# Performance work log

Measured on AMD Instinct MI355X. Metric: run time of the kernel, lower is better.

The kernel has to match this reference:

```python
import jax, jax.numpy as jnp
from jax import lax
import numpy as np

D_MODEL = 1024
BATCH = 8
SEQ = 2048
DEPTH = 4
DEC_BATCH = 128
DEC_SEQ = 8
PAST_LEN = 16384

N_MIXERS = 2
EXPAND = 2
D_INNER = EXPAND * D_MODEL
HEAD_DIM = 64
N_HEADS = D_INNER // HEAD_DIM
N_GROUPS = 8
HEADS_PER_GROUP = N_HEADS // N_GROUPS
D_STATE = 128
CONV_WIDTH = 4
CONV_DIM = D_INNER + 2 * N_GROUPS * D_STATE
D_IN_PROJ = 2 * D_INNER + 2 * N_GROUPS * D_STATE + N_HEADS
CHUNK = 128
POOL_WIDTH = EXPAND * D_MODEL
POOL_WINDOWS = (2, 4, 8, 16)
N_POOL_GROUPS = len(POOL_WINDOWS)
POOL_GROUP_DIM = POOL_WIDTH // N_POOL_GROUPS
POOL_STATE = max(POOL_WINDOWS) - 1
N_SSD_LAYERS = (DEPTH + 1) // 2
N_POOL_LAYERS = DEPTH // 2
EPS = 1e-6


def rmsnorm(x, g):
    xf = x.astype(jnp.float32)
    return xf * lax.rsqrt(jnp.mean(xf * xf, axis=-1, keepdims=True) + EPS) * g.astype(jnp.float32)


def ssd_scan(x, dt, A, B, C, h0):
    b, L, H, P = x.shape
    T = min(CHUNK, L)
    nc = L // T
    G, R, N = N_GROUPS, HEADS_PER_GROUP, D_STATE
    x = x.reshape(b, nc, T, G, R, P)
    dt = dt.reshape(b, nc, T, G, R)
    B = B.reshape(b, nc, T, G, N)
    C = C.reshape(b, nc, T, G, N)
    acum = jnp.cumsum(dt * A.reshape(G, R), axis=2)
    seg = acum[:, :, :, None] - acum[:, :, None, :]
    mask = jnp.tril(jnp.ones((T, T), dtype=bool))[:, :, None, None]
    decay = jnp.where(mask, jnp.exp(jnp.where(mask, seg, 0.0)), 0.0)
    CB = jnp.einsum('bctgn,bcsgn->bctsg', C, B)
    xdt = x * dt[..., None]
    y_intra = jnp.einsum('bctsgr,bcsgrp->bctgrp', CB[..., None] * decay, xdt)
    decay_end = jnp.exp(acum[:, :, -1:] - acum)
    chunk_states = jnp.einsum('bctgn,bctgr,bctgrp->bcgrpn', B, decay_end, xdt)
    chunk_decay = jnp.exp(acum[:, :, -1])

    def step(h, inp):
        s, d = inp
        return d[..., None, None] * h + s, h

    h_final, h_prev = lax.scan(step, h0.reshape(b, G, R, P, N),
                               (jnp.moveaxis(chunk_states, 1, 0), jnp.moveaxis(chunk_decay, 1, 0)))
    h_prev = jnp.moveaxis(h_prev, 0, 1)
    y_inter = jnp.einsum('bctgn,bctgr,bcgrpn->bctgrp', C, jnp.exp(acum), h_prev)
    y = (y_intra + y_inter).reshape(b, L, H, P)
    return y, h_final.reshape(b, H, P, N)


def ssd_branch(h, conv_prev, ssm_prev, w_in, conv_w, conv_b, dt_bias, a_log, d_skip, norm_g, w_out):
    b, L, _ = h.shape
    zxbcdt = h @ w_in
    z = zxbcdt[..., :D_INNER]
    xbc = zxbcdt[..., D_INNER:D_INNER + CONV_DIM].astype(jnp.float32)
    dt_raw = zxbcdt[..., D_INNER + CONV_DIM:].astype(jnp.float32)
    xp = jnp.concatenate([conv_prev.astype(jnp.float32), xbc], axis=1)
    conv = conv_b.astype(jnp.float32) + sum(xp[:, k:k + L] * conv_w[k].astype(jnp.float32)
                                            for k in range(CONV_WIDTH))
    new_conv = xp[:, -(CONV_WIDTH - 1):]
    xbc_act = jax.nn.silu(conv)
    xs = xbc_act[..., :D_INNER].reshape(b, L, N_HEADS, HEAD_DIM)
    Bm = xbc_act[..., D_INNER:D_INNER + N_GROUPS * D_STATE].reshape(b, L, N_GROUPS, D_STATE)
    Cm = xbc_act[..., D_INNER + N_GROUPS * D_STATE:].reshape(b, L, N_GROUPS, D_STATE)
    dt = jax.nn.softplus(dt_raw + dt_bias.astype(jnp.float32))
    A = -jnp.exp(a_log.astype(jnp.float32))
    y, new_ssm = ssd_scan(xs, dt, A, Bm, Cm, ssm_prev.astype(jnp.float32))
    y = (y + d_skip.astype(jnp.float32)[:, None] * xs).reshape(b, L, D_INNER)
    gated = (y * jax.nn.silu(z.astype(jnp.float32))).reshape(b, L, N_GROUPS, D_INNER // N_GROUPS)
    gated = gated * lax.rsqrt(jnp.mean(gated * gated, axis=-1, keepdims=True) + EPS)
    gated = gated.reshape(b, L, D_INNER) * norm_g.astype(jnp.float32)
    return gated.astype(h.dtype) @ w_out, new_conv, new_ssm


def pool_branch(h, pool_prev, start_pos, w_in, w_group, ch_scale, w_out):
    b, L, _ = h.shape
    uz = h @ w_in
    u = uz[..., :POOL_WIDTH].astype(jnp.float32)
    z = uz[..., POOL_WIDTH:].astype(jnp.float32)
    up = jnp.concatenate([pool_prev.astype(jnp.float32), u], axis=1)
    cs = jnp.concatenate([jnp.zeros((b, 1, POOL_WIDTH), jnp.float32), jnp.cumsum(up, axis=1)], axis=1)
    off = POOL_STATE + 1
    pos = start_pos + jnp.arange(L)
    groups = []
    for g, w in enumerate(POOL_WINDOWS):
        sl = slice(g * POOL_GROUP_DIM, (g + 1) * POOL_GROUP_DIM)
        win_sum = cs[:, off:off + L, sl] - cs[:, off - w:off - w + L, sl]
        cnt = jnp.minimum(w, pos + 1).astype(jnp.float32)[None, :, None]
        groups.append(win_sum / cnt - u[..., sl])
    pooled = jnp.stack(groups, axis=2)
    mixed = jnp.einsum('blgc,gcd->blgd', pooled, w_group.astype(jnp.float32)).reshape(b, L, POOL_WIDTH)
    mixed = mixed * ch_scale.astype(jnp.float32) * jax.nn.silu(z)
    return mixed.astype(h.dtype) @ w_out, up[:, -POOL_STATE:]


def trunk(x, c, start_pos, ssm_in, conv_in, pool_in, ada_w, ada_b, norm_g,
          ssd_w_in, ssd_conv_w, ssd_conv_b, ssd_dt_bias, ssd_a_log, ssd_d, ssd_norm_g, ssd_w_out,
          pool_w_in, pool_w_group, pool_scale, pool_w_out, final_norm_g):
    new_ssm, new_conv, new_pool = [], [], []
    sc = jax.nn.silu(c.astype(jnp.float32))
    for i in range(DEPTH):
        mod = sc @ ada_w[i].astype(jnp.float32) + ada_b[i].astype(jnp.float32)
        shift, scale, gate = jnp.split(mod, 3, axis=-1)
        hn = (rmsnorm(x, norm_g[i]) * (1.0 + scale[:, None]) + shift[:, None]).astype(x.dtype)
        j = i // N_MIXERS
        if i % N_MIXERS == 0:
            out, cv, st = ssd_branch(hn, conv_in[j], ssm_in[j], ssd_w_in[j], ssd_conv_w[j], ssd_conv_b[j],
                                     ssd_dt_bias[j], ssd_a_log[j], ssd_d[j], ssd_norm_g[j], ssd_w_out[j])
            new_conv.append(cv)
            new_ssm.append(st)
        else:
            out, ps = pool_branch(hn, pool_in[j], start_pos, pool_w_in[j], pool_w_group[j],
                                  pool_scale[j], pool_w_out[j])
            new_pool.append(ps)
        x = (x.astype(jnp.float32) + (1.0 + gate[:, None]) * out.astype(jnp.float32)).astype(x.dtype)
    y = rmsnorm(x, final_norm_g).astype(x.dtype)
    return y, jnp.stack(new_ssm), jnp.stack(new_conv), jnp.stack(new_pool)


def setup_inputs(seed: int = 0) -> dict:
    key = jax.random.key(seed)
    ks = jax.random.split(key, 24)
    nrm = lambda k, shape, s: jax.random.normal(k, shape, jnp.float32) * s
    dt0 = jnp.exp(jax.random.uniform(ks[10], (N_SSD_LAYERS, N_HEADS), jnp.float32,
                                     np.log(1e-3), np.log(1e-1)))
    return {
        "x_prompt": nrm(ks[0], (BATCH, SEQ, D_MODEL), 1.0),
        "x_sample": nrm(ks[1], (DEC_BATCH, DEC_SEQ, D_MODEL), 1.0),
        "state_ssm": nrm(ks[2], (N_SSD_LAYERS, DEC_BATCH, N_HEADS, HEAD_DIM, D_STATE), 0.1),
        "state_conv": nrm(ks[3], (N_SSD_LAYERS, DEC_BATCH, CONV_WIDTH - 1, CONV_DIM), 1.0),
        "state_pool": nrm(ks[4], (N_POOL_LAYERS, DEC_BATCH, POOL_STATE, POOL_WIDTH), 1.0),
        "c_prompt": nrm(ks[5], (BATCH, D_MODEL), 1.0),
        "c_sample": nrm(ks[6], (DEC_BATCH, D_MODEL), 1.0),
        "ada_w": nrm(ks[7], (DEPTH, D_MODEL, 3 * D_MODEL), 0.1 * D_MODEL ** -0.5),
        "ada_b": nrm(ks[8], (DEPTH, 3 * D_MODEL), 0.02),
        "norm_g": 1.0 + nrm(ks[9], (DEPTH, D_MODEL), 0.02),
        "ssd_w_in": nrm(ks[11], (N_SSD_LAYERS, D_MODEL, D_IN_PROJ), D_MODEL ** -0.5),
        "ssd_conv_w": nrm(ks[12], (N_SSD_LAYERS, CONV_WIDTH, CONV_DIM), CONV_WIDTH ** -0.5),
        "ssd_conv_b": nrm(ks[13], (N_SSD_LAYERS, CONV_DIM), 0.02),
        "ssd_dt_bias": dt0 + jnp.log(-jnp.expm1(-dt0)),
        "ssd_a_log": jnp.log(jax.random.uniform(ks[14], (N_SSD_LAYERS, N_HEADS), jnp.float32, 1.0, 16.0)),
        "ssd_d": 1.0 + nrm(ks[15], (N_SSD_LAYERS, N_HEADS), 0.02),
        "ssd_norm_g": 1.0 + nrm(ks[16], (N_SSD_LAYERS, D_INNER), 0.02),
        "ssd_w_out": nrm(ks[17], (N_SSD_LAYERS, D_INNER, D_MODEL), D_INNER ** -0.5),
        "pool_w_in": nrm(ks[18], (N_POOL_LAYERS, D_MODEL, 2 * POOL_WIDTH), D_MODEL ** -0.5),
        "pool_w_group": nrm(ks[19], (N_POOL_LAYERS, N_POOL_GROUPS, POOL_GROUP_DIM, POOL_GROUP_DIM), POOL_GROUP_DIM ** -0.5),
        "pool_scale": 1.0 + nrm(ks[20], (N_POOL_LAYERS, POOL_WIDTH), 0.1),
        "pool_w_out": nrm(ks[21], (N_POOL_LAYERS, POOL_WIDTH, D_MODEL), POOL_WIDTH ** -0.5),
        "final_norm_g": 1.0 + nrm(ks[22], (D_MODEL,), 0.02),
    }


def reference(x_prompt, x_sample, state_ssm, state_conv, state_pool, c_prompt, c_sample,
              ada_w, ada_b, norm_g, ssd_w_in, ssd_conv_w, ssd_conv_b, ssd_dt_bias, ssd_a_log, ssd_d,
              ssd_norm_g, ssd_w_out, pool_w_in, pool_w_group, pool_scale, pool_w_out, final_norm_g):
    weights = (ada_w, ada_b, norm_g, ssd_w_in, ssd_conv_w, ssd_conv_b, ssd_dt_bias, ssd_a_log, ssd_d,
               ssd_norm_g, ssd_w_out, pool_w_in, pool_w_group, pool_scale, pool_w_out, final_norm_g)
    b = x_prompt.shape[0]
    ssm0 = jnp.zeros((N_SSD_LAYERS, b, N_HEADS, HEAD_DIM, D_STATE), jnp.float32)
    conv0 = jnp.zeros((N_SSD_LAYERS, b, CONV_WIDTH - 1, CONV_DIM), jnp.float32)
    pool0 = jnp.zeros((N_POOL_LAYERS, b, POOL_STATE, POOL_WIDTH), jnp.float32)
    y_prompt, ssm_p, conv_p, pool_p = trunk(x_prompt, c_prompt, 0, ssm0, conv0, pool0, *weights)
    y_sample, ssm_s, conv_s, pool_s = trunk(x_sample, c_sample, PAST_LEN, state_ssm, state_conv,
                                            state_pool, *weights)
    return (y_prompt, y_sample, ssm_p, conv_p, pool_p, ssm_s, conv_s, pool_s)
```

## Files before the change

### kernel.hip

```cpp
#include <hip/hip_runtime.h>
#include <hip/hip_cooperative_groups.h>
#include <cstdio>
namespace cg = cooperative_groups;

#ifndef REP_PROMPT
#define REP_PROMPT 1
#endif
#define LAS __attribute__((address_space(3)))
typedef unsigned short bf16_t;
typedef short bf16x8 __attribute__((ext_vector_type(8)));
typedef float f32x4 __attribute__((ext_vector_type(4)));
typedef float f32x16 __attribute__((ext_vector_type(16)));
typedef unsigned u32x4 __attribute__((ext_vector_type(4)));
typedef unsigned u32x2 __attribute__((ext_vector_type(2)));
typedef float f32x2 __attribute__((ext_vector_type(2)));

constexpr int MP = 16384, MT = 17408, DM = 1024;
constexpr int ZXW = 6144;
constexpr size_t O_SSM_P = 17825792, O_CONV_P = 22020096, O_POOL_P = 22216704, O_SSM_S = 22708224, O_CONV_S = 89817088, O_POOL_S = 92962816;

constexpr size_t WS_WT_SSD_IN = 0;
constexpr size_t WS_WT_SSD_OUT = WS_WT_SSD_IN + 2ull * 6400 * 1024 * 2;
constexpr size_t WS_WT_POOL_IN = WS_WT_SSD_OUT + 2ull * 1024 * 2048 * 2;
constexpr size_t WS_WT_POOL_G = WS_WT_POOL_IN + 2ull * 4096 * 1024 * 2;
// ... 584 lines not shown
}

constexpr int RS = 272;
constexpr int L_XT = 0, L_BN = 17408, L_BT = 52224, L_CN = 87040, L_HB = 121856, L_SM = 139264, L_CW = 141312;
__device__ __forceinline__ int xt_addr(int pr, int t) { return L_XT + pr * RS + ((((t >> 3) ^ (pr >> 1)) & 15) << 4) + (t & 7) * 2; }
__device__ __forceinline__ int bt_addr(int n, int t) { return L_BT + n * RS + ((((t >> 3) ^ (n >> 3)) & 15) << 4) + (t & 7) * 2; }
__device__ __forceinline__ f32x16 mfma32(bf16x8 a, bf16x8 b, f32x16 c) { return __builtin_amdgcn_mfma_f32_32x32x16_bf16(a, b, c, 0, 0, 0); }

#define OPQ(x) asm volatile("" : "+v"(x))
__device__ void ssd_prompt_item(const Params& p, int j, int b, int h, LAS unsigned char* lds) {
    const int tid0 = otid(), wid = __builtin_amdgcn_readfirstlane(tid0 >> 6), g = h >> 2;
    const char* zxc = (const char*)(p.ws + WS_ZX);
    const char* dtc = (const char*)(p.ws + WS_DTRAW);
    char* ygc = (char*)(p.ws + WS_YG);
    const int rowbase = b * 2048;
    LAS float* sm_acum = (LAS float*)(lds + L_SM);
    LAS float* sm_dt = sm_acum + 128;
    LAS float* sm_w = sm_acum + 256;
    LAS float* sm_ea = sm_acum + 384;
    LAS float* cw = (LAS float*)(lds + L_CW);
    const float Ah = -__expf(p.in[14][j * 32 + h]), Dh = p.in[15][j * 32 + h], dtb = p.in[13][j * 32 + h];
    const bool roleB = wid < 4;
    const int qq = wid >> 1, tt = qq ^ (qq >> 1), pt = wid & 1, hp = wid & 1, hn = wid >> 1;

    __syncthreads();
    if (tid0 < 320) {
        const int ch = tid0 < 64 ? h * 64 + tid0 : (tid0 < 192 ? 2048 + g * 128 + (tid0 - 64) : 3072 + g * 128 + (tid0 - 192));
#pragma unroll
        for (int k = 0; k < 4; ++k) cw[k * 320 + tid0] = p.in[11][((size_t)j * 4 + k) * 4096 + ch];
        cw[4 * 320 + tid0] = p.in[12][(size_t)j * 4096 + ch];
    }
    for (int i = tid0; i < 17408 / 4; i += 512) *(LAS unsigned*)(lds + L_HB + i * 4) = 0u;

    u32x4 rawBC[11]; unsigned rawX[11]; float dtp0 = 0.f, dtp1 = 0.f;
    auto prefetch = [&](int t0) {
        int tid = tid0; OPQ(tid);
        const int bt_ = tid & 255, tqb = bt_ >> 4, cg8 = bt_ & 15, tqx = tid >> 5, cp = tid & 31, lane = tid & 63;
        const int colBC = (roleB ? 4096 : 5120) + g * 128 + cg8 * 8, colX = 2048 + h * 64 + cp * 2;
        const int rB = t0 + tqb * 8 - 3, rX = t0 + tqx * 8 - 3;
        const unsigned oB = (unsigned)((rowbase + rB) * ZXW + colBC) * 2u, oX = (unsigned)((rowbase + rX) * ZXW + colX) * 2u;
#pragma unroll
        for (int i = 0; i < 11; ++i) {
            rawBC[i] = (rB + i >= 0) ? *(const u32x4*)(zxc + (oB + (unsigned)i * 12288u)) : (u32x4){0u, 0u, 0u, 0u};
            rawX[i] = (rX + i >= 0) ? *(const unsigned*)(zxc + (oX + (unsigned)i * 12288u)) : 0u;
        }
        if (wid == 0) { const unsigned od = (unsigned)((rowbase + t0 + 2 * lane) * 32 + h) * 4u; dtp0 = *(const float*)(dtc + od); dtp1 = *(const float*)(dtc + (od + 128u)); }
    };
    prefetch(0);

    f32x16 hacc;
#pragma unroll
    for (int i = 0; i < 16; ++i) hacc[i] = 0.f;

#pragma unroll 1
    for (int c = 0; c < 16; ++c) {
        const int t0 = c * 128;
        if (wid == 0) {
            int lane = tid0 & 63; OPQ(lane);
            const float d0 = softplus_f(dtp0 + dtb), d1 = softplus_f(dtp1 + dtb);
            const float a0 = d0 * Ah, a1 = a0 + d1 * Ah;
            float sc = a1;
#pragma unroll
            for (int o = 1; o < 64; o <<= 1) { const float v = __shfl_up(sc, o); if (lane >= o) sc += v; }
            const float c1 = sc, c0 = sc - a1 + a0;
            const float last = __shfl(sc, 63);
            sm_acum[2 * lane] = c0; sm_acum[2 * lane + 1] = c1;
            sm_dt[2 * lane] = d0; sm_dt[2 * lane + 1] = d1;
            sm_w[2 * lane] = __expf(last - c0) * d0; sm_w[2 * lane + 1] = __expf(last - c1) * d1;
            sm_ea[2 * lane] = __expf(c0); sm_ea[2 * lane + 1] = __expf(c1);
        }
        __syncthreads();
        {
            int tid = tid0; OPQ(tid);
            const int bt_ = tid & 255, tqb = bt_ >> 4, cg8 = bt_ & 15;
            const int lcBC = (roleB ? 64 : 192) + cg8 * 8;
            const f32x4 wv0 = *(const LAS f32x4*)(sm_w + tqb * 8), wv1 = *(const LAS f32x4*)(sm_w + tqb * 8 + 4);
            const float wt[8] = {wv0.x, wv0.y, wv0.z, wv0.w, wv1.x, wv1.y, wv1.z, wv1.w};
            const int natbase = (roleB ? L_BN : L_CN) + (tqb * 8) * RS + cg8 * 16;
#pragma unroll
            for (int half = 0; half < 2; ++half) {
                u32x2 nat[8]; u32x4 tr[4];
#pragma unroll
                for (int ipp = 0; ipp < 2; ++ipp) {
                    const int ip = half * 2 + ipp;
                    const float k0a = cw[0 * 320 + lcBC + 2 * ip], k0b = cw[0 * 320 + lcBC + 2 * ip + 1];
                    const float k1a = cw[1 * 320 + lcBC + 2 * ip], k1b = cw[1 * 320 + lcBC + 2 * ip + 1];
                    const float k2a = cw[2 * 320 + lcBC + 2 * ip], k2b = cw[2 * 320 + lcBC + 2 * ip + 1];
                    const float k3a = cw[3 * 320 + lcBC + 2 * ip], k3b = cw[3 * 320 + lcBC + 2 * ip + 1];
                    const float bba = cw[4 * 320 + lcBC + 2 * ip], bbb = cw[4 * 320 + lcBC + 2 * ip + 1];
                    f32x2 rr[11];
#pragma unroll
                    for (int i = 0; i < 11; ++i) { const unsigned v = rawBC[i][ip]; rr[i] = (f32x2){bf_lo(v), bf_hi(v)}; }
                    const f32x2 K0 = {k0a, k0b}, K1 = {k1a, k1b}, K2 = {k2a, k2b}, K3 = {k3a, k3b}, BB = {bba, bbb};
                    float va[8], vb[8];
#pragma unroll
                    for (int t = 0; t < 8; ++t) {
                        const f32x2 v = silu2(BB + K0 * rr[t] + K1 * rr[t + 1] + K2 * rr[t + 2] + K3 * rr[t + 3]);
                        va[t] = v.x; vb[t] = v.y;
                        nat[t][ipp] = cvt_pk_bf16(v.x, v.y);
                    }
                    if (roleB) {
#pragma unroll
                        for (int tp = 0; tp < 4; ++tp) {
                            tr[2 * ipp][tp] = cvt_pk_bf16(va[2 * tp] * wt[2 * tp], va[2 * tp + 1] * wt[2 * tp + 1]);
                            tr[2 * ipp + 1][tp] = cvt_pk_bf16(vb[2 * tp] * wt[2 * tp], vb[2 * tp + 1] * wt[2 * tp + 1]);
                        }
                    }
                }
#pragma unroll
                for (int t = 0; t < 8; ++t) *(LAS u32x2*)(lds + natbase + t * RS + half * 8) = nat[t];
                if (roleB) {
#pragma unroll
                    for (int i = 0; i < 4; ++i) *(LAS u32x4*)(lds + bt_addr(cg8 * 8 + half * 4 + i, tqb * 8)) = tr[i];
                }
                __builtin_amdgcn_sched_barrier(0);
            }
        }
        {
            int tid = tid0; OPQ(tid);
            const int tqx = tid >> 5, cp = tid & 31, lcX = cp * 2;
            const float k0a = cw[0 * 320 + lcX], k0b = cw[0 * 320 + lcX + 1], k1a = cw[1 * 320 + lcX], k1b = cw[1 * 320 + lcX + 1];
            const float k2a = cw[2 * 320 + lcX], k2b = cw[2 * 320 + lcX + 1], k3a = cw[3 * 320 + lcX], k3b = cw[3 * 320 + lcX + 1];
            const float bba = cw[4 * 320 + lcX], bbb = cw[4 * 320 + lcX + 1];
            f32x2 rr[11];
#pragma unroll
            for (int i = 0; i < 11; ++i) rr[i] = (f32x2){bf_lo(rawX[i]), bf_hi(rawX[i])};
            const f32x2 K0 = {k0a, k0b}, K1 = {k1a, k1b}, K2 = {k2a, k2b}, K3 = {k3a, k3b}, BB = {bba, bbb};
            float va[8], vb[8];
#pragma unroll
            for (int t = 0; t < 8; ++t) { const f32x2 v = silu2(BB + K0 * rr[t] + K1 * rr[t + 1] + K2 * rr[t + 2] + K3 * rr[t + 3]); va[t] = v.x; vb[t] = v.y; }
            u32x4 xa, xb;
            xa.x = cvt_pk_bf16(va[0], va[1]); xa.y = cvt_pk_bf16(va[2], va[3]); xa.z = cvt_pk_bf16(va[4], va[5]); xa.w = cvt_pk_bf16(va[6], va[7]);
            xb.x = cvt_pk_bf16(vb[0], vb[1]); xb.y = cvt_pk_bf16(vb[2], vb[3]); xb.z = cvt_pk_bf16(vb[4], vb[5]); xb.w = cvt_pk_bf16(vb[6], vb[7]);
            *(LAS u32x4*)(lds + xt_addr(cp * 2, tqx * 8)) = xa;
            *(LAS u32x4*)(lds + xt_addr(cp * 2 + 1, tqx * 8)) = xb;
        }
        if (c + 1 < 16) prefetch(t0 + 128);
        bf16_t zr[16];
        {
            int ln = tid0 & 63; OPQ(ln);
            const int l31 = ln & 31, hh = ln >> 5;
            const unsigned oz = (unsigned)((rowbase + t0 + tt * 32 + 4 * hh) * ZXW + h * 64 + pt * 32 + l31) * 2u;
#pragma unroll
            for (int rg = 0; rg < 16; ++rg) zr[rg] = *(const bf16_t*)(zxc + (oz + (unsigned)((rg & 3) + 8 * (rg >> 2)) * 12288u));
        }
        __syncthreads();
        f32x16 y;
        {
            int ln = tid0 & 63; OPQ(ln);
            const int l31 = ln & 31, hh = ln >> 5;
            const int cbase = L_CN + (tt * 32 + l31) * RS + 16 * hh, hbase = L_HB + (pt * 32 + l31) * RS + 16 * hh;
#pragma unroll
            for (int i = 0; i < 16; ++i) y[i] = 0.f;
#pragma unroll
            for (int ks = 0; ks < 8; ++ks) { const bf16x8 cfr = *(const LAS bf16x8*)(lds + cbase + ks * 32); const bf16x8 bfr = *(const LAS bf16x8*)(lds + hbase + ks * 32); y = mfma32(cfr, bfr, y); }
#pragma unroll
            for (int rq = 0; rq < 4; ++rq) { const f32x4 e = *(const LAS f32x4*)(sm_ea + tt * 32 + 8 * rq + 4 * hh); y[4 * rq] *= e.x; y[4 * rq + 1] *= e.y; y[4 * rq + 2] *= e.z; y[4 * rq + 3] *= e.w; }
            const int tidx = tt * 32 + l31;
            const float at = sm_acum[tidx];
#pragma unroll 1
            for (int st = 0; st <= tt; ++st) {
                f32x16 s;
#pragma unroll
                for (int i = 0; i < 16; ++i) s[i] = 0.f;
                const int bbase = L_BN + (st * 32 + l31) * RS + 16 * hh;
#pragma unroll
                for (int ks = 0; ks < 8; ++ks) { const bf16x8 afr = *(const LAS bf16x8*)(lds + bbase + ks * 32); const bf16x8 cfr = *(const LAS bf16x8*)(lds + cbase + ks * 32); s = mfma32(afr, cfr, s); }
#pragma unroll
                for (int rq = 0; rq < 4; ++rq) {
                    const int sb0 = st * 32 + 8 * rq + 4 * hh;
                    const f32x4 asv = *(const LAS f32x4*)(sm_acum + sb0), dsv = *(const LAS f32x4*)(sm_dt + sb0);
#pragma unroll
                    for (int i = 0; i < 4; ++i) {
                        float e = at - asv[i];
                        if (sb0 + i > tidx) e = -INFINITY;
                        s[4 * rq + i] *= __expf(e) * dsv[i];
                    }
                }
#pragma unroll
                for (int k2 = 0; k2 < 2; ++k2) {
                    u32x4 au; au.x = cvt_pk_bf16(s[8 * k2], s[8 * k2 + 1]); au.y = cvt_pk_bf16(s[8 * k2 + 2], s[8 * k2 + 3]); au.z = cvt_pk_bf16(s[8 * k2 + 4], s[8 * k2 + 5]); au.w = cvt_pk_bf16(s[8 * k2 + 6], s[8 * k2 + 7]);
                    const int sbase = st * 32 + 16 * k2 + 4 * hh;
                    const u32x2 lo = *(const LAS u32x2*)(lds + xt_addr(pt * 32 + l31, sbase)), hi = *(const LAS u32x2*)(lds + xt_addr(pt * 32 + l31, sbase + 8));
                    u32x4 bu; bu.x = lo.x; bu.y = lo.y; bu.z = hi.x; bu.w = hi.y;
                    y = mfma32(__builtin_bit_cast(bf16x8, au), __builtin_bit_cast(bf16x8, bu), y);
                }
            }
        }
        {
            int ln = tid0 & 63; OPQ(ln);
            const int l31 = ln & 31, hh = ln >> 5;
            const float dec = sm_ea[127];
#pragma unroll
            for (int i = 0; i < 16; ++i) hacc[i] *= dec;
#pragma unroll
            for (int ks = 0; ks < 8; ++ks) {
                const bf16x8 a = *(const LAS bf16x8*)(lds + xt_addr(hp * 32 + l31, ks * 16 + 8 * hh));
                const bf16x8 bb = *(const LAS bf16x8*)(lds + bt_addr(hn * 32 + l31, ks * 16 + 8 * hh));
                hacc = mfma32(a, bb, hacc);
            }
        }
        {
            int ln = tid0 & 63; OPQ(ln);
            const int l31 = ln & 31, hh = ln >> 5;
            const unsigned oy = (unsigned)((rowbase + t0 + tt * 32 + 4 * hh) * 2048 + h * 64 + pt * 32 + l31) * 2u;
#pragma unroll
            for (int rq = 0; rq < 4; ++rq) {
                const u32x2 xv = *(const LAS u32x2*)(lds + xt_addr(pt * 32 + l31, tt * 32 + 8 * rq + 4 * hh));
                const float xs[4] = {bf_lo(xv.x), bf_hi(xv.x), bf_lo(xv.y), bf_hi(xv.y)};
#pragma unroll
                for (int i = 0; i < 4; ++i) {
                    const int rg = 4 * rq + i;
                    const float yv = y[rg] + Dh * xs[i];
                    const float gv = yv * silu_f(bf2f(zr[rg]));
                    *(bf16_t*)(ygc + (oy + (unsigned)(8 * rq + i) * 4096u)) = (bf16_t)(cvt_pk_bf16(gv, 0.f) & 0xffffu);
                }
            }
        }
        __syncthreads();
        {
            int ln = tid0 & 63; OPQ(ln);
            const int l31 = ln & 31, hh = ln >> 5;
#pragma unroll
            for (int rg = 0; rg < 16; ++rg) {
                const int pr = hp * 32 + (rg & 3) + 8 * (rg >> 2) + 4 * hh;
                *(LAS bf16_t*)(lds + L_HB + pr * RS + (hn * 32 + l31) * 2) = (bf16_t)(cvt_pk_bf16(hacc[rg], 0.f) & 0xffffu);
            }
        }
    }
    {
        int ln = tid0 & 63; OPQ(ln);
        const int l31 = ln & 31, hh = ln >> 5;
        float* so = p.out + O_SSM_P + ((size_t)(j * 8 + b) * 32 + h) * 8192;
#pragma unroll
        for (int rg = 0; rg < 16; ++rg) {
            const int pr = hp * 32 + (rg & 3) + 8 * (rg >> 2) + 4 * hh;
            so[pr * 128 + hn * 32 + l31] = hacc[rg];
        }
    }
}

__device__ void ssd_sample_item(const Params& p, int j, int b, int g, LAS unsigned char* lds) {
    const int tid = otid();
    const bf16_t* zx = (const bf16_t*)(p.ws + WS_ZX);
    const float* dtraw = (const float*)(p.ws + WS_DTRAW);
    bf16_t* yg = (bf16_t*)(p.ws + WS_YG);
    LAS float* sx = (LAS float*)lds;
    LAS float* sB = sx + 2048;
    LAS float* sC = sB + 1024;
    LAS float* sdt = sC + 1024;
    LAS float* sdec = sdt + 32;
    const int pp = tid >> 3, nl = (tid & 7) * 4;
    const float* st = p.in[2] + ((size_t)(j * 128 + b) * 32 + g * 4) * 8192;
    f32x4 hs[4][4];
#pragma unroll
    for (int r = 0; r < 4; ++r)
#pragma unroll
        for (int q = 0; q < 4; ++q) hs[r][q] = *(const f32x4*)(st + r * 8192 + pp * 128 + nl + 32 * q);
    __syncthreads();
    {
        const int cc = tid < 256 ? g * 256 + tid : (tid < 384 ? 2048 + g * 128 + (tid - 256) : 3072 + g * 128 + (tid - 384));
        float raw[11];
#pragma unroll
        for (int k = 0; k < 3; ++k) raw[k] = p.in[3][((size_t)(j * 128 + b) * 3 + k) * 4096 + cc];
#pragma unroll
        for (int t = 0; t < 8; ++t) raw[3 + t] = bf2f(zx[(size_t)(MP + b * 8 + t) * ZXW + 2048 + cc]);
        const float w0 = p.in[11][((size_t)j * 4 + 0) * 4096 + cc], w1 = p.in[11][((size_t)j * 4 + 1) * 4096 + cc];
        const float w2 = p.in[11][((size_t)j * 4 + 2) * 4096 + cc], w3 = p.in[11][((size_t)j * 4 + 3) * 4096 + cc];
        const float bs = p.in[12][(size_t)j * 4096 + cc];
        LAS float* dst = tid < 256 ? sx + tid : (tid < 384 ? sB + (tid - 256) : sC + (tid - 384));
        const int dstride = tid < 256 ? 256 : 128;
#pragma unroll
        for (int t = 0; t < 8; ++t) dst[t * dstride] = silu_f(bs + w0 * raw[t] + w1 * raw[t + 1] + w2 * raw[t + 2] + w3 * raw[t + 3]);
        if (tid < 32) {
            const int t = tid >> 2, r = tid & 3, hd = g * 4 + r;
            const float dtv = softplus_f(dtraw[(size_t)(MP + b * 8 + t) * 32 + hd] + p.in[13][j * 32 + hd]);
            sdt[tid] = dtv; sdec[tid] = __expf(-dtv * __expf(p.in[14][j * 32 + hd]));
        }
    }
    __syncthreads();
    float* so = p.out + O_SSM_S + ((size_t)(j * 128 + b) * 32 + g * 4) * 8192;
#pragma unroll
    for (int r = 0; r < 4; ++r) {
        const float Dh = p.in[15][j * 32 + g * 4 + r];
        float ysel = 0.f;
#pragma unroll
        for (int t = 0; t < 8; ++t) {
            const float dtv = sdt[t * 4 + r], dec = sdec[t * 4 + r], dx = dtv * sx[t * 256 + r * 64 + pp];
            float yp = 0.f;
#pragma unroll
            for (int q = 0; q < 4; ++q) {
                const f32x4 B4 = *(const LAS f32x4*)(sB + t * 128 + nl + 32 * q), C4 = *(const LAS f32x4*)(sC + t * 128 + nl + 32 * q);
                hs[r][q] = hs[r][q] * dec + B4 * dx;
                yp += (hs[r][q].x * C4.x + hs[r][q].y * C4.y) + (hs[r][q].z * C4.z + hs[r][q].w * C4.w);
            }
            yp += __shfl_xor(yp, 1); yp += __shfl_xor(yp, 2); yp += __shfl_xor(yp, 4);
            if ((tid & 7) == t) ysel = yp;
        }
        {
            const int t = tid & 7, ch = g * 256 + r * 64 + pp;
            const size_t row = (size_t)(MP + b * 8 + t);
            const float yv = ysel + Dh * sx[t * 256 + r * 64 + pp];
            const float gv = yv * silu_f(bf2f(zx[row * ZXW + ch]));
            yg[row * 2048 + ch] = (bf16_t)(cvt_pk_bf16(gv, 0.f) & 0xffffu);
        }
#pragma unroll
        for (int q = 0; q < 4; ++q) *(f32x4*)(so + r * 8192 + pp * 128 + nl + 32 * q) = hs[r][q];
    }
}

__device__ void phase_scan(const Params& p, int j, LAS unsigned char* lds) {
    for (int item = blockIdx.x; item < 256; item += gridDim.x) {
        const int g = item & 7, k = item >> 3, b = k >> 2, r = k & 3;
        for (int rep = 0; rep < REP_PROMPT; ++rep) ssd_prompt_item(p, j, b, g * 4 + r, lds);
    }
#ifndef NO_SAMPLE
    for (int item = blockIdx.x; item < 1024; item += gridDim.x) ssd_sample_item(p, j, item >> 3, item & 7, lds);
#endif
    const bf16_t* zx = (const bf16_t*)(p.ws + WS_ZX);
    const int gt = blockIdx.x * 512 + otid(), nth = gridDim.x * 512;
    for (int i = gt; i < 136 * 3 * 512; i += nth) {
        const int ch = (i & 511) * 8, k = (i >> 9) % 3, sq = (i >> 9) / 3;
        const size_t row = sq < 8 ? (size_t)(sq * 2048 + 2045 + k) : (size_t)(MP + (sq - 8) * 8 + 5 + k);
        float* dst = sq < 8 ? p.out + O_CONV_P + ((size_t)(j * 8 + sq) * 3 + k) * 4096 + ch : p.out + O_CONV_S + ((size_t)(j * 128 + (sq - 8)) * 3 + k) * 4096 + ch;
        const u32x4 v = *(const u32x4*)(zx + row * ZXW + 2048 + ch);
        *(f32x4*)dst = (f32x4){bf_lo(v.x), bf_hi(v.x), bf_lo(v.y), bf_hi(v.y)}; *(f32x4*)(dst + 4) = (f32x4){bf_lo(v.z), bf_hi(v.z), bf_lo(v.w), bf_hi(v.w)};
    }
}

#define XB_TMO      128
#define XB_XCNT(j)  (256  + 64 * (j))
#define XB_XSUB(j)  (1280 + 64 * (j))
#define XB_XGEN(j)  (2304 + 64 * (j))
#define XB_TOP      3328
#define XB_TOPGEN   3392
#define XCD_BAR_WORDS 3456
#define XB_SPIN_CAP (1u << 22)
__device__ __forceinline__ unsigned xb_ld(unsigned* p)              { return __hip_atomic_load(p, __ATOMIC_RELAXED, __HIP_MEMORY_SCOPE_AGENT); }
__device__ __forceinline__ unsigned xb_add(unsigned* p, unsigned v) { return __hip_atomic_fetch_add(p, v, __ATOMIC_RELAXED, __HIP_MEMORY_SCOPE_AGENT); }
__device__ __forceinline__ unsigned xb_xcc_id() { return (unsigned)__builtin_amdgcn_s_getreg((3 << 11) | 20) & 0xFu; }
#define XB_SPIN(cond, bar) do { unsigned _sp = 0; while (cond) { __builtin_amdgcn_s_sleep(1); \
    if ((++_sp & 255u) == 0u) { if (xb_ld(&(bar)[XB_TMO])) break; if (_sp > XB_SPIN_CAP) { atomicAdd(&(bar)[XB_TMO], 1u); break; } } } } while (0)
struct XcdBarrier { unsigned* bar; unsigned x; volatile LAS unsigned* st; };
__device__ __forceinline__ XcdBarrier xcd_barrier_post(unsigned* bar, volatile LAS unsigned* st) {
    XcdBarrier b; b.bar = bar; b.x = xb_xcc_id(); b.st = st;
    if (threadIdx.x == 0) (void)xb_add(&bar[XB_XCNT(b.x)], 1u);
    return b;
}
__device__ __forceinline__ void xcd_barrier_complete(unsigned* bar, unsigned x, unsigned& nloc, unsigned& nx) {
    const unsigned G = gridDim.x * gridDim.y * gridDim.z;
    unsigned sum, cnt, mine, sp = 0u;
    for (;;) {
        sum = 0u; cnt = 0u; mine = 0u;
#pragma unroll
        for (unsigned j = 0; j < 16; ++j) { const unsigned c = xb_ld(&bar[XB_XCNT(j)]); sum += c; cnt += (c > 0u) ? 1u : 0u; mine = (j == x) ? c : mine; }
        if (sum == G) break;
        __builtin_amdgcn_s_sleep(1);
        if ((++sp & 255u) == 0u) { if (xb_ld(&bar[XB_TMO])) break; if (sp > XB_SPIN_CAP) { atomicAdd(&bar[XB_TMO], 1u); break; } }
    }
    nloc = mine > 0u ? mine : 1u; nx = cnt > 0u ? cnt : 1u;
}
__device__ __forceinline__ void xcd_barrier(const XcdBarrier& b) {
    asm volatile("s_waitcnt vmcnt(0)" ::: "memory");
    __syncthreads();
    if (threadIdx.x == 0) {
        unsigned* bar = b.bar;
        __builtin_amdgcn_s_waitcnt(0);
        unsigned nloc = b.st[0], nx = b.st[1];
        if (nloc == 0u) { xcd_barrier_complete(bar, b.x, nloc, nx); b.st[0] = nloc; b.st[1] = nx; }
        const unsigned old = xb_add(&bar[XB_XSUB(b.x)], 1u);
        const unsigned gen = old / nloc;
        if (old + 1u == (gen + 1u) * nloc) {
            __builtin_amdgcn_fence(__ATOMIC_RELEASE, "agent");
            asm volatile("s_waitcnt vmcnt(0)" ::: "memory");
            const unsigned og = xb_add(&bar[XB_TOP], 1u);
            const unsigned tg = og / nx;
            if (og + 1u == (tg + 1u) * nx) xb_add(&bar[XB_TOPGEN], 1u);
            else XB_SPIN(xb_ld(&bar[XB_TOPGEN]) == tg, bar);
            __builtin_amdgcn_fence(__ATOMIC_ACQUIRE, "agent");
            xb_add(&bar[XB_XGEN(b.x)], 1u);
            asm volatile("s_waitcnt vmcnt(0)" ::: "memory");
        } else {
            XB_SPIN(xb_ld(&bar[XB_XGEN(b.x)]) == gen, bar);
            __builtin_amdgcn_fence(__ATOMIC_ACQUIRE, "agent");
            asm volatile("s_waitcnt vmcnt(0)" ::: "memory");
        }
    }
    __syncthreads();
}

#ifndef REP_PREP0
#define REP_PREP0 1
#endif
#ifndef REP_SMALL
#define REP_SMALL 1
#endif
#ifndef REP_GGRP
#define REP_GGRP 1
#endif
#ifndef REP_GGRP
#define REP_GGRP 1
#endif
#ifndef REP_SYNC
#define REP_SYNC 1
#endif
#ifndef REP_SCAN
#define REP_SCAN 1
#endif
#ifndef REP_GIN
#define REP_GIN 1
#endif
#ifndef REP_GOUT
#define REP_GOUT 1
#endif
#ifndef REP_ELEM
#define REP_ELEM 1
#endif
#define GSYNC() do { for (int _r = 0; _r < REP_SYNC; ++_r) xcd_barrier(xb); } while (0)
__global__ __launch_bounds__(512, 2) void hybrid_fwd(const float* i0, const float* i1, const float* i2, const float* i3, const float* i4, const float* i5, const float* i6, const float* i7,
        const float* i8, const float* i9, const float* i10, const float* i11, const float* i12, const float* i13, const float* i14, const float* i15, const float* i16, const float* i17,
        const float* i18, const float* i19, const float* i20, const float* i21, const float* i22, float* outp, unsigned char* wsp, WTab wt) {
    Params p;
    p.in[0] = i0; p.in[1] = i1; p.in[2] = i2; p.in[3] = i3; p.in[4] = i4; p.in[5] = i5; p.in[6] = i6; p.in[7] = i7; p.in[8] = i8; p.in[9] = i9; p.in[10] = i10; p.in[11] = i11;
    p.in[12] = i12; p.in[13] = i13; p.in[14] = i14; p.in[15] = i15; p.in[16] = i16; p.in[17] = i17; p.in[18] = i18; p.in[19] = i19; p.in[20] = i20; p.in[21] = i21; p.in[22] = i22;
    p.out = outp; p.ws = wsp;
    extern __shared__ __attribute__((aligned(16))) unsigned char smem[];
    LAS unsigned char* lds = (LAS unsigned char*)smem;
    cg::grid_group grid = cg::this_grid();
    unsigned char* ws = p.ws;
    volatile LAS unsigned* xst = (volatile LAS unsigned*)(lds + LDS_XB);
    if (threadIdx.x == 0) { xst[0] = 0u; xst[1] = 0u; }
    __syncthreads();
    const XcdBarrier xb = xcd_barrier_post((unsigned*)(ws + WS_BAR), xst);

    for (int rep = 0; rep < REP_PREP0; ++rep) phase_prep0(p, wt, lds);
    grid.sync();
#pragma unroll 1
    for (int mode_ = 0; mode_ < 2 * REP_SMALL; ++mode_) {
        const int mode = mode_ % 2;
        pg8::SmallSched S; S.mode = mode; S.G = (int)gridDim.x; S.c = (int)blockIdx.x; S.lda = 1024; S.ldb = 1024; S.K = 1024;
        S.A0 = (const char*)(ws + (mode == 0 ? WS_AC : WS_SHIFTA)); S.ada = (const char*)(ws + WS_WT_ADA); S.ssd_in = (const char*)(ws + WS_WT_SSD_IN); S.pool_in = (const char*)(ws + WS_WT_POOL_IN);
        EpiSmall E; E.mode = mode; E.mod = (float*)(ws + WS_MOD); E.ada_b = p.in[8]; E.shiftA = (bf16_t*)(ws + WS_SHIFTA); E.sb = (float*)(ws + WS_SB);
#ifndef NO_GSMALL
        pg8::gemm_phase<EpiSmall, pg8::SmallSched>(lds, S, E);
#endif
        if (mode == 1) phase_xprep(p);
        GSYNC();
    }
    unsigned* tailw = (unsigned*)(ws + WS_BAR) + 3584;
    unsigned* tmow = (unsigned*)(ws + WS_BAR) + XB_TMO;
#pragma unroll 1
    for (int layer = 0; layer < 4; ++layer) {
        const int j = layer >> 1; const bool ssd = (layer & 1) == 0;
        {
            pg8::InSched S;
            S.init(ssd ? 6400 : 4096, ws + WS_APRIME, ssd ? ws + WS_WT_SSD_IN + (size_t)j * 6400 * 1024 * 2 : ws + WS_WT_POOL_IN + (size_t)j * 4096 * 1024 * 2, layer > 0 ? tailw + 64 * (layer - 1) : nullptr, tmow);
            EpiIn E; E.ssq = (const float*)(ws + WS_SSQ) + (size_t)layer * 17408; E.sb = (const float*)(ws + WS_SB) + (size_t)layer * 136 * 6400; E.out = (bf16_t*)(ws + WS_ZX);
            E.ldo = ssd ? ZXW : 4096; E.nbf = ssd ? ZXW : 4096; E.dtraw = ssd ? (float*)(ws + WS_DTRAW) : nullptr;
            for (int rep = 0; rep < REP_GIN; ++rep) pg8::gemm_phase<EpiIn, pg8::InSched>(lds, S, E);
        }
        GSYNC();
        if (ssd) { for (int rep = 0; rep < REP_SCAN; ++rep) phase_scan(p, j, lds); } else { for (int rep = 0; rep < REP_ELEM; ++rep) phase_pool(p, j); }
        GSYNC();
        if (ssd) { for (int rep = 0; rep < REP_ELEM; ++rep) phase_ssdnorm(p, j); }
        else {
            pg8::MainSched S; S.init(MT, 2048, 512, 2048, 512, ws + WS_YG, ws + WS_WT_POOL_G + (size_t)j * 2048 * 512 * 2, 1);
            EpiGrp E; E.uz = (const bf16_t*)(ws + WS_ZX); E.chs = p.in[20] + (size_t)j * 2048; E.out = (bf16_t*)(ws + WS_A2);
            for (int rep = 0; rep < REP_GGRP; ++rep) pg8::gemm_phase<EpiGrp, pg8::MainSched>(lds, S, E);
        }
        GSYNC();
#pragma unroll 1
        for (int part = 0; part < 2; ++part) {
            pg8::MainSched S; S.init(part == 0 ? MP : MT, 1024, 2048, 2048, 2048, ws + WS_A2, ssd ? ws + WS_WT_SSD_OUT + (size_t)j * 1024 * 2048 * 2 : ws + WS_WT_POOL_OUT + (size_t)j * 1024 * 2048 * 2, 30, part);
            EpiOut E; float* xw = (float*)(ws + WS_XW);
            E.xin_p = layer == 0 ? p.in[0] : xw; E.xin_s = layer == 0 ? p.in[1] : xw + (size_t)MP * DM; E.xw = xw;
            E.modl = (const float*)(ws + WS_MOD) + (size_t)layer * 3072; E.ng_next = layer < 3 ? p.in[9] + (size_t)(layer + 1) * 1024 : nullptr;
            E.aprime = (bf16_t*)(ws + WS_APRIME); E.ssq = (float*)(ws + WS_SSQ) + (size_t)(layer + 1) * 17408;
            pg8::gemm_phase<EpiOut, pg8::MainSched>(lds, S, E);
            if (part == 0) GSYNC();
        }
        if (blockIdx.x < 16) {
            asm volatile("s_waitcnt vmcnt(0)" ::: "memory");
            __syncthreads();
            if (threadIdx.x == 0) { __builtin_amdgcn_fence(__ATOMIC_RELEASE, "agent"); asm volatile("s_waitcnt vmcnt(0)" ::: "memory"); __hip_atomic_fetch_add(tailw + 64 * layer, 1u, __ATOMIC_RELAXED, __HIP_MEMORY_SCOPE_AGENT); }
        }
    }
    phase_final(p, 0, MP, 16);
    GSYNC();
    phase_final(p, MP, MT, 0);
}

extern "C" void kernel_launch(void* const* d_in, const int* in_sizes, int n_in, void* d_out, int out_size, void* d_ws, size_t ws_size, hipStream_t stream) {
    static int grid = 0;
    if (grid == 0) {
        if (n_in != 23 || ws_size < WS_END) { fprintf(stderr, "kernel_launch: unexpected n_in %d or ws_size %zu (need %zu)\n", n_in, ws_size, (size_t)WS_END); grid = -1; return; }
        int dev = 0, cus = 0, per_cu = 0;
        hipGetDevice(&dev);
        hipDeviceGetAttribute(&cus, hipDeviceAttributeMultiprocessorCount, dev);
        if (hipFuncSetAttribute((const void*)hybrid_fwd, hipFuncAttributeMaxDynamicSharedMemorySize, LDS_BYTES) != hipSuccess) { fprintf(stderr, "kernel_launch: hipFuncSetAttribute failed\n"); grid = -1; return; }
        if (hipOccupancyMaxActiveBlocksPerMultiprocessor(&per_cu, (const void*)hybrid_fwd, 512, LDS_BYTES) != hipSuccess || per_cu < 1) { fprintf(stderr, "kernel_launch: occupancy query gave %d\n", per_cu); (void)hipGetLastError(); per_cu = 1; }
        grid = cus * 1;
    }
    if (grid < 0) return;
    WTab wt{};
    unsigned char* ws = (unsigned char*)d_ws;
    int nj = 0, tb = 0;
    auto add = [&](int srci, long long soff, size_t dst_off, int K, int N, int Npad) {
        WJob& w = wt.wj[nj++]; w.src = (const float*)d_in[srci] + soff; w.doff = (long long)dst_off; w.K = K; w.N = N; w.tiles_n = Npad / 64; w.tile_begin = tb; tb += (K / 64) * (Npad / 64);
    };
    for (int i = 0; i < 4; ++i) add(7, (long long)i * 1024 * 3072, WS_WT_ADA + (size_t)i * 3072 * 1024 * 2, 1024, 3072, 3072);
    for (int j = 0; j < 2; ++j) add(10, (long long)j * 1024 * 6176, WS_WT_SSD_IN + (size_t)j * 6400 * 1024 * 2, 1024, 6176, 6400);
    for (int j = 0; j < 2; ++j) add(18, (long long)j * 1024 * 4096, WS_WT_POOL_IN + (size_t)j * 4096 * 1024 * 2, 1024, 4096, 4096);
    for (int j = 0; j < 2; ++j) add(17, (long long)j * 2048 * 1024, WS_WT_SSD_OUT + (size_t)j * 1024 * 2048 * 2, 2048, 1024, 1024);
    for (int j = 0; j < 2; ++j) add(21, (long long)j * 2048 * 1024, WS_WT_POOL_OUT + (size_t)j * 1024 * 2048 * 2, 2048, 1024, 1024);
    for (int q = 0; q < 8; ++q) add(19, (long long)q * 512 * 512, WS_WT_POOL_G + (size_t)q * 512 * 512 * 2, 512, 512, 512);
    wt.wtiles = tb;
    if (hipMemsetAsync(ws + WS_BAR, 0, 16384, stream) != hipSuccess) { fprintf(stderr, "kernel_launch: memset of the barrier words failed\n"); return; }
    const float* ip[23]; for (int i = 0; i < 23; ++i) ip[i] = (const float*)d_in[i];
    float* outp = (float*)d_out;
    void* args[26];
    for (int i = 0; i < 23; ++i) args[i] = (void*)&ip[i];
    args[23] = (void*)&outp; args[24] = (void*)&ws; args[25] = (void*)&wt;
    hipError_t e = hipLaunchCooperativeKernel((const void*)hybrid_fwd, dim3(grid), dim3(512), args, LDS_BYTES, stream);
    if (e != hipSuccess) fprintf(stderr, "cooperative launch failed: %s (grid %d)\n", hipGetErrorString(e), grid);
}
```

Measured before the change: 2.357 ms.

## Interleave SSD state update with output MFMAs and prefetch sample states

```diff
diff --git a/kernel.hip b/kernel.hip
--- a/kernel.hip
+++ b/kernel.hip
@@ -760,8 +760,21 @@
             const int cbase = L_CN + (tt * 32 + l31) * RS + 16 * hh, hbase = L_HB + (pt * 32 + l31) * RS + 16 * hh;
 #pragma unroll
             for (int i = 0; i < 16; ++i) y[i] = 0.f;
-#pragma unroll
-            for (int ks = 0; ks < 8; ++ks) { const bf16x8 cfr = *(const LAS bf16x8*)(lds + cbase + ks * 32); const bf16x8 bfr = *(const LAS bf16x8*)(lds + hbase + ks * 32); y = mfma32(cfr, bfr, y); }
+            {
+                const float dec = sm_ea[127];
+#pragma unroll
+                for (int i = 0; i < 16; ++i) hacc[i] *= dec;
+            }
+            bf16x8 cf[8];
+#pragma unroll
+            for (int ks = 0; ks < 8; ++ks) {
+                cf[ks] = *(const LAS bf16x8*)(lds + cbase + ks * 32);
+                const bf16x8 bfr = *(const LAS bf16x8*)(lds + hbase + ks * 32);
+                const bf16x8 a = *(const LAS bf16x8*)(lds + xt_addr(hp * 32 + l31, ks * 16 + 8 * hh));
+                const bf16x8 bb = *(const LAS bf16x8*)(lds + bt_addr(hn * 32 + l31, ks * 16 + 8 * hh));
+                y = mfma32(cf[ks], bfr, y);
+                hacc = mfma32(a, bb, hacc);
+            }
 #pragma unroll
             for (int rq = 0; rq < 4; ++rq) { const f32x4 e = *(const LAS f32x4*)(sm_ea + tt * 32 + 8 * rq + 4 * hh); y[4 * rq] *= e.x; y[4 * rq + 1] *= e.y; y[4 * rq + 2] *= e.z; y[4 * rq + 3] *= e.w; }
             const int tidx = tt * 32 + l31;
@@ -773,7 +786,7 @@
                 for (int i = 0; i < 16; ++i) s[i] = 0.f;
                 const int bbase = L_BN + (st * 32 + l31) * RS + 16 * hh;
 #pragma unroll
-                for (int ks = 0; ks < 8; ++ks) { const bf16x8 afr = *(const LAS bf16x8*)(lds + bbase + ks * 32); const bf16x8 cfr = *(const LAS bf16x8*)(lds + cbase + ks * 32); s = mfma32(afr, cfr, s); }
+                for (int ks = 0; ks < 8; ++ks) { const bf16x8 afr = *(const LAS bf16x8*)(lds + bbase + ks * 32); s = mfma32(afr, cf[ks], s); }
 #pragma unroll
                 for (int rq = 0; rq < 4; ++rq) {
                     const int sb0 = st * 32 + 8 * rq + 4 * hh;
@@ -798,19 +811,6 @@
         {
             int ln = tid0 & 63; OPQ(ln);
             const int l31 = ln & 31, hh = ln >> 5;
-            const float dec = sm_ea[127];
-#pragma unroll
-            for (int i = 0; i < 16; ++i) hacc[i] *= dec;
-#pragma unroll
-            for (int ks = 0; ks < 8; ++ks) {
-                const bf16x8 a = *(const LAS bf16x8*)(lds + xt_addr(hp * 32 + l31, ks * 16 + 8 * hh));
-                const bf16x8 bb = *(const LAS bf16x8*)(lds + bt_addr(hn * 32 + l31, ks * 16 + 8 * hh));
-                hacc = mfma32(a, bb, hacc);
-            }
-        }
-        {
-            int ln = tid0 & 63; OPQ(ln);
-            const int l31 = ln & 31, hh = ln >> 5;
             const unsigned oy = (unsigned)((rowbase + t0 + tt * 32 + 4 * hh) * 2048 + h * 64 + pt * 32 + l31) * 2u;
 #pragma unroll
             for (int rq = 0; rq < 4; ++rq) {
@@ -848,7 +848,7 @@
     }
 }
 
-__device__ void ssd_sample_item(const Params& p, int j, int b, int g, LAS unsigned char* lds) {
+__device__ void ssd_sample_all(const Params& p, int j, LAS unsigned char* lds) {
     const int tid = otid();
     const bf16_t* zx = (const bf16_t*)(p.ws + WS_ZX);
     const float* dtraw = (const float*)(p.ws + WS_DTRAW);
@@ -859,61 +859,93 @@
     LAS float* sdt = sC + 1024;
     LAS float* sdec = sdt + 32;
     const int pp = tid >> 3, nl = (tid & 7) * 4;
-    const float* st = p.in[2] + ((size_t)(j * 128 + b) * 32 + g * 4) * 8192;
+    int item = (int)blockIdx.x;
     f32x4 hs[4][4];
-#pragma unroll
-    for (int r = 0; r < 4; ++r)
-#pragma unroll
-        for (int q = 0; q < 4; ++q) hs[r][q] = *(const f32x4*)(st + r * 8192 + pp * 128 + nl + 32 * q);
-    __syncthreads();
-    {
-        const int cc = tid < 256 ? g * 256 + tid : (tid < 384 ? 2048 + g * 128 + (tid - 256) : 3072 + g * 128 + (tid - 384));
-        float raw[11];
-#pragma unroll
-        for (int k = 0; k < 3; ++k) raw[k] = p.in[3][((size_t)(j * 128 + b) * 3 + k) * 4096 + cc];
-#pragma unroll
-        for (int t = 0; t < 8; ++t) raw[3 + t] = bf2f(zx[(size_t)(MP + b * 8 + t) * ZXW + 2048 + cc]);
-        const float w0 = p.in[11][((size_t)j * 4 + 0) * 4096 + cc], w1 = p.in[11][((size_t)j * 4 + 1) * 4096 + cc];
-        const float w2 = p.in[11][((size_t)j * 4 + 2) * 4096 + cc], w3 = p.in[11][((size_t)j * 4 + 3) * 4096 + cc];
-        const float bs = p.in[12][(size_t)j * 4096 + cc];
-        LAS float* dst = tid < 256 ? sx + tid : (tid < 384 ? sB + (tid - 256) : sC + (tid - 384));
-        const int dstride = tid < 256 ? 256 : 128;
-#pragma unroll
-        for (int t = 0; t < 8; ++t) dst[t * dstride] = silu_f(bs + w0 * raw[t] + w1 * raw[t + 1] + w2 * raw[t + 2] + w3 * raw[t + 3]);
-        if (tid < 32) {
-            const int t = tid >> 2, r = tid & 3, hd = g * 4 + r;
-            const float dtv = softplus_f(dtraw[(size_t)(MP + b * 8 + t) * 32 + hd] + p.in[13][j * 32 + hd]);
-            sdt[tid] = dtv; sdec[tid] = __expf(-dtv * __expf(p.in[14][j * 32 + hd]));
-        }
-    }
-    __syncthreads();
-    float* so = p.out + O_SSM_S + ((size_t)(j * 128 + b) * 32 + g * 4) * 8192;
-#pragma unroll
-    for (int r = 0; r < 4; ++r) {
-        const float Dh = p.in[15][j * 32 + g * 4 + r];
-        float ysel = 0.f;
+    if (item < 1024) {
+        const float* st = p.in[2] + ((size_t)(j * 128 + (item >> 3)) * 32 + (item & 7) * 4) * 8192;
+#pragma unroll
+        for (int r = 0; r < 4; ++r)
+#pragma unroll
+            for (int q = 0; q < 4; ++q) hs[r][q] = *(const f32x4*)(st + r * 8192 + pp * 128 + nl + 32 * q);
+    }
+#pragma unroll 1
+    for (; item < 1024; item += (int)gridDim.x) {
+        const int b = item >> 3, g = item & 7;
+        __syncthreads();
+        {
+            const int cc = tid < 256 ? g * 256 + tid : (tid < 384 ? 2048 + g * 128 + (tid - 256) : 3072 + g * 128 + (tid - 384));
+            float raw[11];
+#pragma unroll
+            for (int k = 0; k < 3; ++k) raw[k] = p.in[3][((size_t)(j * 128 + b) * 3 + k) * 4096 + cc];
+#pragma unroll
+            for (int t = 0; t < 8; ++t) raw[3 + t] = bf2f(zx[(size_t)(MP + b * 8 + t) * ZXW + 2048 + cc]);
+            const float w0 = p.in[11][((size_t)j * 4 + 0) * 4096 + cc], w1 = p.in[11][((size_t)j * 4 + 1) * 4096 + cc];
+            const float w2 = p.in[11][((size_t)j * 4 + 2) * 4096 + cc], w3 = p.in[11][((size_t)j * 4 + 3) * 4096 + cc];
+            const float bs = p.in[12][(size_t)j * 4096 + cc];
+            LAS float* dst = tid < 256 ? sx + tid : (tid < 384 ? sB + (tid - 256) : sC + (tid - 384));
+            const int dstride = tid < 256 ? 256 : 128;
+#pragma unroll
+            for (int t = 0; t < 8; ++t) dst[t * dstride] = silu_f(bs + w0 * raw[t] + w1 * raw[t + 1] + w2 * raw[t + 2] + w3 * raw[t + 3]);
+            if (tid < 32) {
+                const int t = tid >> 2, r = tid & 3, hd = g * 4 + r;
+                const float dtv = softplus_f(dtraw[(size_t)(MP + b * 8 + t) * 32 + hd] + p.in[13][j * 32 + hd]);
+                sdt[tid] = dtv; sdec[tid] = __expf(-dtv * __expf(p.in[14][j * 32 + hd]));
+            }
+        }
+        const int tsel = tid & 7;
+        const size_t row = (size_t)(MP + b * 8 + tsel);
+        bf16_t zv[4];
+#pragma unroll
+        for (int r = 0; r < 4; ++r) zv[r] = zx[row * ZXW + g * 256 + r * 64 + pp];
+        const int nitem = item + (int)gridDim.x;
+        f32x4 hn[4][4];
+        if (nitem < 1024) {
+            const float* st = p.in[2] + ((size_t)(j * 128 + (nitem >> 3)) * 32 + (nitem & 7) * 4) * 8192;
+#pragma unroll
+            for (int r = 0; r < 4; ++r)
+#pragma unroll
+                for (int q = 0; q < 4; ++q) hn[r][q] = *(const f32x4*)(st + r * 8192 + pp * 128 + nl + 32 * q);
+        }
+        __syncthreads();
+        float ysel[4] = {0.f, 0.f, 0.f, 0.f};
 #pragma unroll
         for (int t = 0; t < 8; ++t) {
-            const float dtv = sdt[t * 4 + r], dec = sdec[t * 4 + r], dx = dtv * sx[t * 256 + r * 64 + pp];
-            float yp = 0.f;
+            const f32x4 dt4 = *(const LAS f32x4*)(sdt + t * 4), dc4 = *(const LAS f32x4*)(sdec + t * 4);
+            const float dx[4] = {dt4.x * sx[t * 256 + pp], dt4.y * sx[t * 256 + 64 + pp], dt4.z * sx[t * 256 + 128 + pp], dt4.w * sx[t * 256 + 192 + pp]};
+            const float dc[4] = {dc4.x, dc4.y, dc4.z, dc4.w};
+            float yp[4] = {0.f, 0.f, 0.f, 0.f};
 #pragma unroll
             for (int q = 0; q < 4; ++q) {
                 const f32x4 B4 = *(const LAS f32x4*)(sB + t * 128 + nl + 32 * q), C4 = *(const LAS f32x4*)(sC + t * 128 + nl + 32 * q);
-                hs[r][q] = hs[r][q] * dec + B4 * dx;
-                yp += (hs[r][q].x * C4.x + hs[r][q].y * C4.y) + (hs[r][q].z * C4.z + hs[r][q].w * C4.w);
-            }
-            yp += __shfl_xor(yp, 1); yp += __shfl_xor(yp, 2); yp += __shfl_xor(yp, 4);
-            if ((tid & 7) == t) ysel = yp;
-        }
-        {
-            const int t = tid & 7, ch = g * 256 + r * 64 + pp;
-            const size_t row = (size_t)(MP + b * 8 + t);
-            const float yv = ysel + Dh * sx[t * 256 + r * 64 + pp];
-            const float gv = yv * silu_f(bf2f(zx[row * ZXW + ch]));
+#pragma unroll
+                for (int r = 0; r < 4; ++r) {
+                    hs[r][q] = hs[r][q] * dc[r] + B4 * dx[r];
+                    yp[r] += (hs[r][q].x * C4.x + hs[r][q].y * C4.y) + (hs[r][q].z * C4.z + hs[r][q].w * C4.w);
+                }
+            }
+#pragma unroll
+            for (int r = 0; r < 4; ++r) {
+                float v = yp[r];
+                v += __shfl_xor(v, 1); v += __shfl_xor(v, 2); v += __shfl_xor(v, 4);
+                if (tsel == t) ysel[r] = v;
+            }
+        }
+        float* so = p.out + O_SSM_S + ((size_t)(j * 128 + b) * 32 + g * 4) * 8192;
+#pragma unroll
+        for (int r = 0; r < 4; ++r) {
+            const int ch = g * 256 + r * 64 + pp;
+            const float yv = ysel[r] + p.in[15][j * 32 + g * 4 + r] * sx[tsel * 256 + r * 64 + pp];
+            const float gv = yv * silu_f(bf2f(zv[r]));
             yg[row * 2048 + ch] = (bf16_t)(cvt_pk_bf16(gv, 0.f) & 0xffffu);
-        }
-#pragma unroll
-        for (int q = 0; q < 4; ++q) *(f32x4*)(so + r * 8192 + pp * 128 + nl + 32 * q) = hs[r][q];
+#pragma unroll
+            for (int q = 0; q < 4; ++q) *(f32x4*)(so + r * 8192 + pp * 128 + nl + 32 * q) = hs[r][q];
+        }
+        if (nitem < 1024) {
+#pragma unroll
+            for (int r = 0; r < 4; ++r)
+#pragma unroll
+                for (int q = 0; q < 4; ++q) hs[r][q] = hn[r][q];
+        }
     }
 }
 
@@ -922,9 +954,7 @@
         const int g = item & 7, k = item >> 3, b = k >> 2, r = k & 3;
         for (int rep = 0; rep < REP_PROMPT; ++rep) ssd_prompt_item(p, j, b, g * 4 + r, lds);
     }
-#ifndef NO_SAMPLE
-    for (int item = blockIdx.x; item < 1024; item += gridDim.x) ssd_sample_item(p, j, item >> 3, item & 7, lds);
-#endif
+    ssd_sample_all(p, j, lds);
     const bf16_t* zx = (const bf16_t*)(p.ws + WS_ZX);
     const int gt = blockIdx.x * 512 + otid(), nth = gridDim.x * 512;
     for (int i = gt; i < 136 * 3 * 512; i += nth) {
@@ -1042,7 +1072,8 @@
     const XcdBarrier xb = xcd_barrier_post((unsigned*)(ws + WS_BAR), xst);
 
     for (int rep = 0; rep < REP_PREP0; ++rep) phase_prep0(p, wt, lds);
-    grid.sync();
+    if (wt.wtiles < 0) grid.sync();
+    xcd_barrier(xb);
 #pragma unroll 1
     for (int mode_ = 0; mode_ < 2 * REP_SMALL; ++mode_) {
         const int mode = mode_ % 2;
```

New measurement: 2.333 ms. Within noise of the previous version (-1.0%).
